# Performance work log

Measured on AMD Instinct MI355X. Metric: run time of the kernel, lower is better.

## Reference

```python
"""Hybrid bidirectional encoder layer: Griffin-style parallel branches (LongNet dilated sliding-window attention with T5 relative bias, and order-2 bidirectional Hyena long convolution), Mamba-style SiLU gate paths, per-channel sigmoid merge gates, one output projection and Gemma-2 sandwich RMSNorm.

Inputs: x_prompt (BATCH, SEQ, D_MODEL), x_sample (DEC_BATCH, DEC_SEQ, D_MODEL), shared weights.
Outputs: (y_prompt (BATCH, SEQ, D_MODEL), y_sample (DEC_BATCH, DEC_SEQ, D_MODEL)).
"""
import math
import jax, jax.numpy as jnp
from jax import lax
import numpy as np

D_MODEL = 1024
BATCH = 2
SEQ = 8192
DEPTH = 1
DEC_BATCH = 4
DEC_SEQ = 4096

EPS = 1e-6
HEAD_DIM = 64
ATTN_GROUPS = ((128, 1), (512, 4), (2048, 16))
N_GROUPS = 3
HEADS_PER_GROUP = D_MODEL // 128
N_ATTN_HEADS = N_GROUPS * HEADS_PER_GROUP
ATTN_QKV_WIDTH = N_ATTN_HEADS * HEAD_DIM
ATTN_WIDTH = HEADS_PER_GROUP * HEAD_DIM
HYENA_WIDTH = D_MODEL
HYENA_ORDER = 2
SHORT_CONV = 3
FILTER_EMB = 33
N_BANDS = (FILTER_EMB - 1) // 2
FILTER_HIDDEN = 64
DECAY_TARGET = 1e-2
FAST_DECAY_PCT = 0.3
SLOW_DECAY_PCT = 1.5
NUM_BUCKETS = 32
MAX_DISTANCE = 1024
NEG_INF = -1e30
IN_SIZES = (ATTN_QKV_WIDTH, ATTN_QKV_WIDTH, ATTN_QKV_WIDTH, ATTN_WIDTH, 3 * HYENA_WIDTH, HYENA_WIDTH, 2 * D_MODEL)
IN_WIDTH = 3 * ATTN_QKV_WIDTH + ATTN_WIDTH + 4 * HYENA_WIDTH + 2 * D_MODEL


def _split_points():
    return [int(c) for c in np.cumsum(IN_SIZES)[:-1]]


def _rms_norm(x, g):
    xf = x.astype(jnp.float32)
    y = xf * lax.rsqrt(jnp.mean(xf * xf, axis=-1, keepdims=True) + EPS)
    return (y * g.astype(jnp.float32)).astype(x.dtype)


def _t5_bucket(rel):
    half = NUM_BUCKETS // 2
    max_exact = half // 2
    n = jnp.abs(rel)
    nf = jnp.maximum(n, 1).astype(jnp.float32)
    large = max_exact + (jnp.log(nf / max_exact) / math.log(MAX_DISTANCE / max_exact) * (half - max_exact)).astype(jnp.int32)
    large = jnp.minimum(large, half - 1)
    return jnp.where(rel > 0, half, 0) + jnp.where(n < max_exact, n, large)


def _dilated_window_attention(q, k, v, bias_table, window, dilation):
    b, s, h, hd = q.shape
    r = dilation
    blk = window // (2 * dilation)
    lr = s // r
    nb = -(-lr // blk)
    lp = nb * blk

    def to_sub(t):
        t = t.reshape(b, lr, r, h, hd).transpose(0, 2, 1, 3, 4)
        return jnp.pad(t, ((0, 0), (0, 0), (0, lp - lr), (0, 0), (0, 0)))

    def neighbours(t):
        t = jnp.pad(t, ((0, 0), (0, 0), (blk, blk), (0, 0), (0, 0))).reshape(b, r, nb + 2, blk, h, hd)
        return jnp.concatenate([t[:, :, :-2], t[:, :, 1:-1], t[:, :, 2:]], axis=3)

    qb = to_sub(q).reshape(b, r, nb, blk, h, hd).astype(jnp.float32)
    kb = neighbours(to_sub(k)).astype(jnp.float32)
    vb = neighbours(to_sub(v)).astype(jnp.float32)
    qi = jnp.arange(blk)[:, None]
    kj = jnp.arange(3 * blk)[None, :] - blk
    delta = kj - qi
    bias = bias_table.astype(jnp.float32)[_t5_bucket(delta * r)].transpose(2, 0, 1)
    key_sub = jnp.arange(nb)[:, None, None] * blk + kj[None]
    valid = (jnp.abs(delta) <= blk)[None] & (key_sub >= 0) & (key_sub < lr)
    logits = jnp.einsum('brnqhd,brnkhd->brnhqk', qb, kb) * (hd ** -0.5) + bias
    logits = jnp.where(valid[:, None], logits, NEG_INF)
    m = jnp.max(logits, axis=-1, keepdims=True)
    p = jnp.exp(logits - m)
    den = jnp.sum(p, axis=-1)
    o = jnp.einsum('brnhqk,brnkhd->brnqhd', p, vb) / jnp.swapaxes(den, -1, -2)[..., None]
    lse = m[..., 0] + jnp.log(den)
    o = o.reshape(b, r, lp, h, hd)[:, :, :lr].transpose(0, 2, 1, 3, 4).reshape(b, s, h, hd)
    lse = jnp.swapaxes(lse, -1, -2).reshape(b, r, lp, h)[:, :, :lr].transpose(0, 2, 1, 3).reshape(b, s, h)
    return o, lse


def _hyena_filters(length, w1, b1, w2, b2, w3, b3, w4, freq):
    f32 = jnp.float32
    t = jnp.linspace(0.0, 1.0, length, dtype=f32)[:, None]
    ang = (2.0 * math.pi / length) * jnp.arange(length, dtype=f32)[:, None]
    bands = jnp.linspace(1e-4, N_BANDS - 1, N_BANDS, dtype=f32)[None]
    z = jnp.concatenate([t, jnp.cos(ang * bands), -jnp.sin(ang * bands)], axis=-1)
    fr = freq.astype(f32)
    hdn = jnp.sin(fr * (z @ w1.astype(f32) + b1.astype(f32)))
    hdn = jnp.sin(fr * (hdn @ w2.astype(f32) + b2.astype(f32)))
    hdn = jnp.sin(fr * (hdn @ w3.astype(f32) + b3.astype(f32)))
    filt = hdn @ w4.astype(f32)
    max_decay = math.log(DECAY_TARGET) / FAST_DECAY_PCT
    min_decay = math.log(DECAY_TARGET) / SLOW_DECAY_PCT
    deltas = jnp.abs(jnp.linspace(min_decay, max_decay, HYENA_WIDTH, dtype=f32))
    decay = jnp.exp(-t * deltas[None])
    return filt.reshape(length, HYENA_ORDER, 2, HYENA_WIDTH) * decay[:, None, None]


def _long_conv(z, h_fwd, h_bwd, skip):
    length = z.shape[1]
    c = z.shape[-1]
    kcirc = jnp.concatenate([h_fwd, jnp.zeros((1, c), jnp.float32), h_bwd[:0:-1]], axis=0)
    zf = z.astype(jnp.float32)
    spec = jnp.fft.rfft(zf, n=2 * length, axis=1) * jnp.fft.rfft(kcirc, axis=0)[None]
    y = jnp.fft.irfft(spec, n=2 * length, axis=1)[:, :length]
    return y + zf * skip.astype(jnp.float32)


def _layer(x, rel_bias, pre_g, post_g, w_in, conv_w, conv_b, fw1, fb1, fw2, fb2, fw3, fb3, fw4, ffreq, skip, w_br_a, w_br_h, w_out):
    b, s, _ = x.shape
    f32 = jnp.float32
    hn = _rms_norm(x, pre_g)
    proj = jnp.einsum('bsd,de->bse', hn, w_in)
    q, k, v, gate_a, u_hy, gate_h, merge = jnp.split(proj, _split_points(), axis=-1)
    q = q.reshape(b, s, N_GROUPS, HEADS_PER_GROUP, HEAD_DIM)
    k = k.reshape(b, s, N_GROUPS, HEADS_PER_GROUP, HEAD_DIM)
    v = v.reshape(b, s, N_GROUPS, HEADS_PER_GROUP, HEAD_DIM)

    outs, lses = [], []
    for g, (window, dilation) in enumerate(ATTN_GROUPS):
        o_g, lse_g = _dilated_window_attention(q[:, :, g], k[:, :, g], v[:, :, g], rel_bias[:, g * HEADS_PER_GROUP:(g + 1) * HEADS_PER_GROUP], window, dilation)
        outs.append(o_g)
        lses.append(lse_g)
    wts = jax.nn.softmax(jnp.stack(lses), axis=0)
    attn = jnp.einsum('gbsh,gbshd->bshd', wts, jnp.stack(outs)).reshape(b, s, ATTN_WIDTH).astype(x.dtype)
    attn_branch = jnp.einsum('bse,ed->bsd', attn * jax.nn.silu(gate_a), w_br_a)

    up = jnp.pad(u_hy, ((0, 0), (1, 1), (0, 0)))
    u_c = up[:, :-2] * conv_w[0] + up[:, 1:-1] * conv_w[1] + up[:, 2:] * conv_w[2] + conv_b
    hv, hx1, hx2 = jnp.split(u_c, 3, axis=-1)
    filt = _hyena_filters(s, fw1, fb1, fw2, fb2, fw3, fb3, fw4, ffreq)
    zz = hx1.astype(f32) * _long_conv(hv, filt[:, 0, 0], filt[:, 0, 1], skip[0])
    zz = hx2.astype(f32) * _long_conv(zz, filt[:, 1, 0], filt[:, 1, 1], skip[1])
    hy = zz.astype(x.dtype)
    hy_branch = jnp.einsum('bse,ed->bsd', hy * jax.nn.silu(gate_h), w_br_h)

    g_a, g_h = jnp.split(merge, 2, axis=-1)
    merged = jax.nn.sigmoid(g_a) * attn_branch + jax.nn.sigmoid(g_h) * hy_branch
    out = jnp.einsum('bsd,de->bse', merged, w_out)
    return x + _rms_norm(out, post_g)


def setup_inputs(seed: int = 0) -> dict:
    key = jax.random.key(seed)
    ks = jax.random.split(key, 20)

    def nrm(k, shape, scale):
        return scale * jax.random.normal(k, shape, jnp.float32)

    D, L = D_MODEL, DEPTH
    return {
        'x_prompt': nrm(ks[0], (BATCH, SEQ, D), 1.0),
        'x_sample': nrm(ks[1], (DEC_BATCH, DEC_SEQ, D), 1.0),
        'rel_bias': nrm(ks[2], (NUM_BUCKETS, N_ATTN_HEADS), 0.2),
        'pre_norm_g': 1.0 + nrm(ks[3], (L, D), 0.1),
        'post_norm_g': 1.0 + nrm(ks[4], (L, D), 0.1),
        'w_in': nrm(ks[5], (L, D, IN_WIDTH), D ** -0.5),
        'conv_w': nrm(ks[6], (L, SHORT_CONV, 3 * HYENA_WIDTH), SHORT_CONV ** -0.5),
        'conv_b': nrm(ks[7], (L, 3 * HYENA_WIDTH), 0.02),
        'filt_w1': nrm(ks[8], (L, FILTER_EMB, FILTER_HIDDEN), FILTER_EMB ** -0.5),
        'filt_b1': nrm(ks[9], (L, FILTER_HIDDEN), 0.1),
        'filt_w2': nrm(ks[10], (L, FILTER_HIDDEN, FILTER_HIDDEN), FILTER_HIDDEN ** -0.5),
        'filt_b2': nrm(ks[11], (L, FILTER_HIDDEN), 0.1),
        'filt_w3': nrm(ks[12], (L, FILTER_HIDDEN, FILTER_HIDDEN), FILTER_HIDDEN ** -0.5),
        'filt_b3': nrm(ks[13], (L, FILTER_HIDDEN), 0.1),
        'filt_w4': nrm(ks[14], (L, FILTER_HIDDEN, HYENA_ORDER * 2 * HYENA_WIDTH), 0.05 * FILTER_HIDDEN ** -0.5),
        'filt_freq': 1.0 + nrm(ks[15], (L, FILTER_HIDDEN), 0.1),
        'hyena_skip': nrm(ks[16], (L, HYENA_ORDER, HYENA_WIDTH), 1.0),
        'w_branch_a': nrm(ks[17], (L, ATTN_WIDTH, D), ATTN_WIDTH ** -0.5),
        'w_branch_h': nrm(ks[18], (L, HYENA_WIDTH, D), HYENA_WIDTH ** -0.5),
        'w_out': nrm(ks[19], (L, D, D), D ** -0.5),
    }


def reference(x_prompt, x_sample, rel_bias, pre_norm_g, post_norm_g, w_in, conv_w, conv_b, filt_w1, filt_b1, filt_w2, filt_b2, filt_w3, filt_b3, filt_w4, filt_freq, hyena_skip, w_branch_a, w_branch_h, w_out):
    def run(x):
        for l in range(DEPTH):
            x = _layer(x, rel_bias, pre_norm_g[l], post_norm_g[l], w_in[l], conv_w[l], conv_b[l], filt_w1[l], filt_b1[l], filt_w2[l], filt_b2[l], filt_w3[l], filt_b3[l], filt_w4[l], filt_freq[l], hyena_skip[l], w_branch_a[l], w_branch_h[l], w_out[l])
        return x

    y_prompt = run(x_prompt)
    y_sample = run(x_sample)
    return (y_prompt, y_sample)
```

## Files before the change

kernel.hip:

```cpp
#include <hip/hip_runtime.h>
#include <hip/hip_cooperative_groups.h>
#include <cstdio>
#include <cstdint>
namespace cg = cooperative_groups;

#define GAS __attribute__((address_space(1)))
#define LAS __attribute__((address_space(3)))
typedef unsigned short bf16;
typedef short bf16x8 __attribute__((ext_vector_type(8)));
typedef short s16x4 __attribute__((ext_vector_type(4)));
typedef float f32x4 __attribute__((ext_vector_type(4)));
typedef unsigned u32x4 __attribute__((ext_vector_type(4)));
typedef unsigned u32x2 __attribute__((ext_vector_type(2)));

constexpr int NWAVES = 8, NTHREADS = 512;
constexpr int LDS_BYTES = 147456;
constexpr int RING_BYTES = 131072;
constexpr int MISC_OFF = RING_BYTES + 320;
constexpr int HY_W4_OFF = RING_BYTES + 2048;
constexpr int DM = 1024, MTOK = 32768, HTOK = 16384;
constexpr float EPS = 1e-6f;
constexpr size_t MiB = (size_t)1 << 20;
constexpr size_t WS_CTL = 0, WS_WT = 1 * MiB, WS_WBA = 23 * MiB, WS_WBH = 24 * MiB, WS_WO = 26 * MiB, WS_HDN = 28 * MiB, WS_BT = 31 * MiB, WS_XN = 32 * MiB, WS_R = 96 * MiB;
constexpr size_t R_QK = 0, R_VT = 96 * MiB, R_GA = 144 * MiB;
// ... 268 lines not shown
        __builtin_amdgcn_global_load_lds((const unsigned*)((const char*)(gbase) + (size_t)((unsigned)_R * (ld) + (unsigned)(_C * 2))), (LAS unsigned*)(lds + (bufoff) + ldsw + _i * 8192), 16, 0, 0); } } while (0)
#define RA 0
#define RB 1
#define PG8_LDA(dst, b, h) do { _Pragma("unroll") for (int m = 0; m < 4; ++m) _Pragma("unroll") for (int k = 0; k < 2; ++k) dst[m][k] = *(const LAS bf16x8*)(lds + PG8_SA(b, h) + aoff + m * 2048 + k * 1024); } while (0)
#define PG8_LDB(dst, b, h) do { _Pragma("unroll") for (int n = 0; n < 2; ++n) _Pragma("unroll") for (int k = 0; k < 2; ++k) dst[n][k] = *(const LAS bf16x8*)(lds + PG8_SB(b, h) + boff + n * 2048 + k * 1024); } while (0)
#define PG8_MMA(ai, bj, At, Bt) do { __builtin_amdgcn_s_setprio(1); _Pragma("unroll") for (int m = 0; m < 4; ++m) _Pragma("unroll") for (int n = 0; n < 2; ++n) _Pragma("unroll") for (int k = 0; k < 2; ++k) \
        acc[ai][bj][m][n] = __builtin_amdgcn_mfma_f32_16x16x32_bf16(Bt[n][k], At[m][k], acc[ai][bj][m][n], 0, 0, 0); __builtin_amdgcn_s_setprio(0); } while (0)
#define PG8_WAIT_V(n) asm volatile("s_waitcnt vmcnt(" #n ")" ::: "memory")
#define PG8_WAIT_L(n) asm volatile("s_waitcnt lgkmcnt(" #n ")" ::: "memory")
#define PG8_BAR __builtin_amdgcn_s_barrier()
#define PG8_SCHED __builtin_amdgcn_sched_barrier(0)
    int ui = 0;
    const char* cA; const char* cB; unsigned clda, cldb; int nt;
    { GUnit u0; if (!gemm_next(P, ph, hf, 0, c, G, u0)) return; cA = u0.A; cB = u0.B; clda = u0.lda; cldb = u0.ldb; nt = u0.nt; }
    f32x4 acc[2][2][4][2];
#pragma unroll
    for (int a = 0; a < 2; ++a)
#pragma unroll
        for (int b = 0; b < 2; ++b)
#pragma unroll
            for (int m = 0; m < 4; ++m)
#pragma unroll
                for (int n = 0; n < 2; ++n) acc[a][b][m][n] = (f32x4){0.f, 0.f, 0.f, 0.f};
    bf16x8 At[4][2], B0[2][2], B1[2][2];
    const size_t kstep = 128;
    {
        const size_t hA = (size_t)HALF * clda, hB = (size_t)HALF * cldb;
        PG8_STAGE(PG8_SB(0, 0), cB, cldb, RB); PG8_STAGE(PG8_SB(0, 1), cB + hB, cldb, RB); PG8_STAGE(PG8_SA(0, 0), cA, clda, RA); PG8_STAGE(PG8_SA(0, 1), cA + hA, clda, RA);
        if (wr == 1) PG8_BAR;
        PG8_WAIT_V(2); PG8_BAR;
        PG8_STAGE(PG8_SB(1, 0), cB + kstep, cldb, RB); PG8_STAGE(PG8_SA(1, 0), cA + kstep, clda, RA); PG8_STAGE(PG8_SB(1, 1), cB + hB + kstep, cldb, RB);
        PG8_WAIT_V(6); PG8_BAR;
    }
    for (;;) {
        bool has_next = false; const char* nA = cA; const char* nB = cB; unsigned nlda = clda, nldb = cldb; int nnt = nt;
        const size_t hA = (size_t)HALF * clda;
        for (int t = 0; t < nt; t += 2) {
            const bool last = (t == nt - 2);
            if (last) { GUnit un; has_next = gemm_next(P, ph, hf, ui + 1, c, G, un); if (has_next) { nA = un.A; nB = un.B; nlda = un.lda; nldb = un.ldb; nnt = un.nt; } }
            const char* a1 = cA + (size_t)(t + 1) * kstep;
            const char* a2 = last ? nA : cA + (size_t)(t + 2) * kstep; const char* b2 = last ? nB : cB + (size_t)(t + 2) * kstep;
            const unsigned lda2 = last ? nlda : clda, ldb2 = last ? nldb : cldb; const size_t hA2 = (size_t)HALF * lda2, hB2 = (size_t)HALF * ldb2;
            const char* a3 = a2 + kstep; const char* b3 = b2 + kstep;
            PG8_LDB(B0, 0, 0); PG8_LDB(B1, 0, 1); PG8_SCHED; PG8_LDA(At, 0, 0); PG8_STAGE(PG8_SA(1, 1), a1 + hA, clda, RA);
            PG8_WAIT_V(8); PG8_WAIT_L(0); PG8_BAR; PG8_MMA(0, 0, At, B0); PG8_MMA(0, 1, At, B1); PG8_BAR; PG8_SCHED;
            PG8_LDA(At, 0, 1); PG8_STAGE(PG8_SB(0, 0), b2, ldb2, RB); PG8_STAGE(PG8_SB(0, 1), b2 + hB2, ldb2, RB); PG8_STAGE(PG8_SA(0, 0), a2, lda2, RA);
            PG8_WAIT_V(8); PG8_WAIT_L(0); PG8_BAR; PG8_MMA(1, 0, At, B0); PG8_MMA(1, 1, At, B1); PG8_BAR; PG8_SCHED;
            PG8_LDB(B0, 1, 0); PG8_LDB(B1, 1, 1); PG8_SCHED; PG8_LDA(At, 1, 0); PG8_STAGE(PG8_SA(0, 1), a2 + hA2, lda2, RA);
            PG8_WAIT_V(8); PG8_WAIT_L(0); PG8_BAR; PG8_MMA(0, 0, At, B0); PG8_MMA(0, 1, At, B1); PG8_BAR; PG8_SCHED;
            PG8_LDA(At, 1, 1); PG8_STAGE(PG8_SB(1, 0), b3, ldb2, RB); PG8_STAGE(PG8_SB(1, 1), b3 + hB2, ldb2, RB); PG8_STAGE(PG8_SA(1, 0), a3, lda2, RA);
            PG8_WAIT_V(8); PG8_WAIT_L(0); PG8_BAR; PG8_MMA(1, 0, At, B0); PG8_MMA(1, 1, At, B1); PG8_BAR; PG8_SCHED;
        }
        if (wr == 0) PG8_BAR;
        { GUnit ue; (void)gemm_next(P, ph, hf, ui, c, G, ue); gemm_epi(acc, ue, wr, wc, fr, fq); }
        if (!has_next) break;
#pragma unroll
        for (int a = 0; a < 2; ++a)
#pragma unroll
            for (int b = 0; b < 2; ++b)
#pragma unroll
                for (int m = 0; m < 4; ++m)
#pragma unroll
                    for (int n = 0; n < 2; ++n) acc[a][b][m][n] = (f32x4){0.f, 0.f, 0.f, 0.f};
        cA = nA; cB = nB; clda = nlda; cldb = nldb; nt = nnt; ++ui;
        if (wr == 1) PG8_BAR;
    }
    PG8_WAIT_V(0);
    PG8_BAR;
#undef PG8_SA
#undef PG8_SB
#undef PG8_STAGE
#undef RA
#undef RB
#undef PG8_LDA
#undef PG8_LDB
#undef PG8_MMA
#undef PG8_WAIT_V
#undef PG8_WAIT_L
#undef PG8_BAR
#undef PG8_SCHED
}
}

__device__ __forceinline__ void p0_transpose_item(const float* W, int ldw, int c0, int ncols, int K, bf16* WT, int row_off, LAS float* scr, int item, int lane) {
    const int nblk = ncols / 32, kb = item / nblk, nb = item % nblk, k0 = 64 * kb, n0 = 32 * nb;
#pragma unroll 8
    for (int i = 0; i < 32; ++i) { const int kk = 2 * i + (lane >> 5); scr[kk * 33 + (lane & 31)] = W[(size_t)(k0 + kk) * ldw + c0 + n0 + (lane & 31)]; }
    LDS_WAIT(); asm volatile("" ::: "memory");
    const int c = lane & 7;
#pragma unroll
    for (int j = 0; j < 4; ++j) { const int n = (lane >> 3) + 8 * j; const LAS float* s = scr + (8 * c) * 33 + n;
        u32x4 o; o.x = pk2(s[0 * 33], s[1 * 33]); o.y = pk2(s[2 * 33], s[3 * 33]); o.z = pk2(s[4 * 33], s[5 * 33]); o.w = pk2(s[6 * 33], s[7 * 33]);
        *(u32x4*)(WT + (size_t)(row_off + n0 + n) * K + k0 + 8 * c) = o; }
    LDS_WAIT(); asm volatile("" ::: "memory");
}
__device__ __forceinline__ float rdlane(float v, int l) { return __builtin_bit_cast(float, __builtin_amdgcn_readlane(__builtin_bit_cast(int, v), l)); }

__device__ __forceinline__ void p0_prologue(const Args& P, LAS unsigned char* lds, int vcu, int G, int wave, int lane) {
    LAS float* scr = (LAS float*)(lds + wave * 16384);
    const int gw = vcu * NWAVES + wave, NGW = G * NWAVES;
    unsigned char* ws = P.ws;
    constexpr int IT_BLK = 16 * 16;
    constexpr int NIT = 22 * IT_BLK + (512 / 64) * (1024 / 32) + 2 * (1024 / 64) * (1024 / 32);
    for (int it = gw; it < NIT; it += NGW) {
        int r = it;
        if (r < 22 * IT_BLK) { const int b = r / IT_BLK; r -= b * IT_BLK;
            const int src = (b == 0) ? 0 : (b == 1) ? 3 : (b == 2) ? 1 : (b == 3) ? 4 : (b == 4) ? 2 : (b == 5) ? 5 : (b == 6) ? 9 : (b == 7) ? 6 : (b == 8) ? 7 : (b == 9) ? 8 : b;
            p0_transpose_item(P.w_in, 11264, src * 512, 512, 1024, (bf16*)(ws + WS_WT), b * 512, scr, r, lane); continue; }
        r -= 22 * IT_BLK;
        if (r < 256) { p0_transpose_item(P.wba, 1024, 0, 1024, 512, (bf16*)(ws + WS_WBA), 0, scr, r, lane); continue; }
        r -= 256;
        if (r < 512) { p0_transpose_item(P.wbh, 1024, 0, 1024, 1024, (bf16*)(ws + WS_WBH), 0, scr, r, lane); continue; }
        r -= 512;
        p0_transpose_item(P.wout, 1024, 0, 1024, 1024, (bf16*)(ws + WS_WO), 0, scr, r, lane);
    }
    {
        f32x4 g4[4];
#pragma unroll
        for (int j = 0; j < 4; ++j) g4[j] = ((const f32x4*)P.pre_g)[lane + 64 * j];
        for (int m = gw; m < MTOK; m += NGW) {
            const float* xrow = (m < HTOK) ? P.xp + (size_t)m * DM : P.xs + (size_t)(m - HTOK) * DM;
            const f32x4* xr = (const f32x4*)xrow + lane;
            f32x4 v[4]; float s = 0.f;
#pragma unroll
            for (int j = 0; j < 4; ++j) { v[j] = xr[64 * j]; s += (v[j].x * v[j].x + v[j].y * v[j].y) + (v[j].z * v[j].z + v[j].w * v[j].w); }
            const float rstd = 1.0f / sqrtf(wave_sum(s) * (1.f / DM) + EPS);
            unsigned long long* o8 = (unsigned long long*)((bf16*)(ws + WS_XN) + (size_t)m * DM) + lane;
#pragma unroll
            for (int j = 0; j < 4; ++j) o8[64 * j] = (unsigned long long)pk2(v[j].x * rstd * g4[j].x, v[j].y * rstd * g4[j].y) | ((unsigned long long)pk2(v[j].z * rstd * g4[j].z, v[j].w * rstd * g4[j].w) << 32);
        }
    }
    {
        const float fr = P.ffreq[lane], b1 = P.fb1[lane], b2 = P.fb2[lane], b3 = P.fb3[lane];
        for (int row = gw; row < 12288; row += NGW) {
            const int Lf = (row < 8192) ? 8192 : 4096, t = (row < 8192) ? row : row - 8192;
            const float tt = (float)t * (1.0f / (float)(Lf - 1));
            const float ang = (6.283185307179586f / (float)Lf) * (float)t;
            const int k = (lane >= 17) ? lane - 17 : lane - 1;
            const float band = 1e-4f + (float)(k & 15) * ((15.0f - 1e-4f) / 15.0f);
            const float a = ang * band;
            float z = (lane == 0) ? tt : ((lane <= 16) ? cosf(a) : -sinf(a));
            float acc = b1;
#pragma unroll
            for (int i = 0; i < 33; ++i) acc += rdlane(z, i) * P.fw1[i * 64 + lane];
            float h = sinf(fr * acc);
            acc = b2;
#pragma unroll 16
            for (int i = 0; i < 64; ++i) acc += rdlane(h, i) * P.fw2[i * 64 + lane];
            h = sinf(fr * acc);
            acc = b3;
#pragma unroll 16
            for (int i = 0; i < 64; ++i) acc += rdlane(h, i) * P.fw3[i * 64 + lane];
            h = sinf(fr * acc);
            ((float*)(ws + WS_HDN))[(size_t)row * 64 + lane] = h;
        }
    }
    {
        float* BT = (float*)(ws + WS_BT);
        for (int e = gw * 64 + lane; e < 3 * 8 * 129; e += NGW * 64) {
            const int g = e / (8 * 129), h = (e / 129) % 8, dd = e % 129;
            const int r = (g == 0) ? 1 : (g == 1 ? 4 : 16);
            const int rel = (dd - 64) * r; const int n = rel < 0 ? -rel : rel;
            const float nf = (float)(n > 1 ? n : 1);
            int large = 8 + (int)(logf(nf / 8.0f) / 4.852030263919617f * 8.0f);
            large = large < 15 ? large : 15;
            const int bucket = (rel > 0 ? 16 : 0) + (n < 8 ? n : large);
            BT[e] = P.rel_bias[bucket * 24 + g * 8 + h];
        }
    }
}

constexpr int AT_OB = 0, AT_LSE = 98304, AT_BT = 98304 + 3072;
__device__ __forceinline__ void attn_unit(const Args& P, LAS unsigned char* lds, int hf, int ch, int h, int tid, int wave, int lane) {
    const int S = hf ? 4096 : 8192, tps = S / 256, seq = ch / tps, T0 = (ch % tps) * 256, hs = seq * S;
    unsigned char* R = P.ws + WS_R;
    const bf16* QK = (const bf16*)(R + R_QK); const bf16* VT = (const bf16*)(R + R_VT); const bf16* GA = (const bf16*)(R + R_GA);
    bf16* AS = (bf16*)((unsigned char*)P.out + (size_t)hf * 64 * MiB + O_AS);
    LAS float* BTL = (LAS float*)(lds + AT_BT); LAS float* LSE = (LAS float*)(lds + AT_LSE);
    const float* BT = (const float*)(P.ws + WS_BT);
    if (tid < 3 * 129) { const int g = tid / 129, dd = tid % 129; BTL[g * 132 + dd] = BT[(g * 8 + h) * 129 + dd]; }
    __syncthreads();
    const int a = lane & 15, gq = lane >> 4;
    for (int wt = wave; wt < 48; wt += 8) {
        const int g = wt >> 4, j = wt & 15;
        const int r = (g == 0) ? 1 : (g == 1 ? 4 : 16);
        const int c = (g == 0) ? 0 : (g == 1 ? (j & 3) : j);
        const int i0 = (g == 0) ? (T0 + 16 * j) : (g == 1 ? (T0 / 4 + 16 * (j >> 2)) : (T0 / 16));
        const int lr = S / r;
        const bf16* qk_g = QK + g * 1024 + h * 64 + 8 * gq;
        const bf16* qp = qk_g + (size_t)(hs + (i0 + a) * r + c) * 3072;
        const bf16x8 q0 = *(const bf16x8*)qp, q1 = *(const bf16x8*)(qp + 32);
        f32x4 s[9];
#pragma unroll
        for (int kt = 0; kt < 9; ++kt) {
            int ki = i0 - 64 + 16 * kt + a; ki = ki < 0 ? 0 : (ki > lr - 1 ? lr - 1 : ki);
            const bf16* kp = qk_g + 512 + (size_t)(hs + ki * r + c) * 3072;
            const bf16x8 k0 = *(const bf16x8*)kp, k1 = *(const bf16x8*)(kp + 32);
            f32x4 z = {0.f, 0.f, 0.f, 0.f};
            z = __builtin_amdgcn_mfma_f32_16x16x32_bf16(k0, q0, z, 0, 0, 0);
            s[kt] = __builtin_amdgcn_mfma_f32_16x16x32_bf16(k1, q1, z, 0, 0, 0);
        }
        float mx = -1e30f;
#pragma unroll
        for (int kt = 0; kt < 9; ++kt)
#pragma unroll
            for (int rg = 0; rg < 4; ++rg) {
                const int kk = 16 * kt + 4 * gq + rg, dd = kk - a, ki = i0 - 64 + kk;
                const bool ok = (dd >= 0) && (dd <= 128) && (ki >= 0) && (ki < lr);
                const float v = ok ? s[kt][rg] + BTL[g * 132 + (dd < 0 ? 0 : (dd > 128 ? 128 : dd))] : -1e30f;
                s[kt][rg] = v; mx = fmaxf(mx, v);
            }
        mx = fmaxf(mx, __shfl_xor(mx, 16)); mx = fmaxf(mx, __shfl_xor(mx, 32));
        float ls = 0.f;
#pragma unroll
        for (int kt = 0; kt < 9; ++kt)
#pragma unroll
            for (int rg = 0; rg < 4; ++rg) { const float p = __expf(s[kt][rg] - mx); s[kt][rg] = p; ls += p; }
        ls += __shfl_xor(ls, 16); ls += __shfl_xor(ls, 32);
        f32x4 o[4];
#pragma unroll
        for (int dt = 0; dt < 4; ++dt) o[dt] = (f32x4){0.f, 0.f, 0.f, 0.f};
        const bf16* vt_g = VT + (size_t)(g * 512 + h * 64 + a) * HTOK + hs + c * lr;
#pragma unroll
        for (int pp = 0; pp < 5; ++pp) {
            const int kt0 = 2 * pp, kt1 = 2 * pp + 1;
            bf16x8 pf;
            { const unsigned w0 = pk2(s[kt0][0], s[kt0][1]), w1 = pk2(s[kt0][2], s[kt0][3]);
              unsigned w2 = 0u, w3 = 0u; if (kt1 < 9) { w2 = pk2(s[kt1 < 9 ? kt1 : 8][0], s[kt1 < 9 ? kt1 : 8][1]); w3 = pk2(s[kt1 < 9 ? kt1 : 8][2], s[kt1 < 9 ? kt1 : 8][3]); }
              const u32x4 pw = {w0, w1, w2, w3}; pf = __builtin_bit_cast(bf16x8, pw); }
            int ks0 = i0 - 64 + 16 * kt0 + 4 * gq; ks0 = ks0 < 0 ? 0 : (ks0 > lr - 4 ? lr - 4 : ks0);
            int ks1 = i0 - 64 + 16 * kt1 + 4 * gq; ks1 = ks1 < 0 ? 0 : (ks1 > lr - 4 ? lr - 4 : ks1);
#pragma unroll
            for (int dt = 0; dt < 4; ++dt) {
                const bf16* vp = vt_g + (size_t)(16 * dt) * HTOK;
                const u32x2 va = *(const u32x2*)(vp + ks0);
                u32x2 vb = {0u, 0u}; if (kt1 < 9) vb = *(const u32x2*)(vp + ks1);
                const u32x4 vw = {va.x, va.y, vb.x, vb.y};
                o[dt] = __builtin_amdgcn_mfma_f32_16x16x32_bf16(__builtin_bit_cast(bf16x8, vw), pf, o[dt], 0, 0, 0);
            }
        }
        const float inv = 1.0f / ls;
        const int tl = (i0 + a) * r + c - T0;
#pragma unroll
        for (int dt = 0; dt < 4; ++dt) {
            const u32x2 w = {pk2(o[dt][0] * inv, o[dt][1] * inv), pk2(o[dt][2] * inv, o[dt][3] * inv)};
            *(LAS u32x2*)(lds + AT_OB + ((g * 256 + tl) * 64 + 16 * dt + 4 * gq) * 2) = w;
        }
        if (gq == 0) LSE[g * 256 + tl] = mx + __logf(ls);
    }
    __syncthreads();
    for (int it = tid; it < 2048; it += NTHREADS) {
        const int tl = it >> 3, ck = it & 7;
        const float l0 = LSE[tl], l1 = LSE[256 + tl], l2 = LSE[512 + tl];
        const float m = fmaxf(l0, fmaxf(l1, l2));
        float w0 = __expf(l0 - m), w1 = __expf(l1 - m), w2 = __expf(l2 - m);
        const float iw = 1.0f / (w0 + w1 + w2); w0 *= iw; w1 *= iw; w2 *= iw;
        const u32x4 a0 = *(const LAS u32x4*)(lds + AT_OB + ((0 * 256 + tl) * 64 + 8 * ck) * 2);
        const u32x4 a1 = *(const LAS u32x4*)(lds + AT_OB + ((1 * 256 + tl) * 64 + 8 * ck) * 2);
        const u32x4 a2 = *(const LAS u32x4*)(lds + AT_OB + ((2 * 256 + tl) * 64 + 8 * ck) * 2);
        const size_t row = (size_t)(hs + T0 + tl);
        const u32x4 gv = *(const u32x4*)(GA + row * 512 + h * 64 + 8 * ck);
        u32x4 ov;
#define AT_MIX(F) pk2((w0 * bflo(a0.F) + w1 * bflo(a1.F) + w2 * bflo(a2.F)) * bflo(gv.F), (w0 * bfhi(a0.F) + w1 * bfhi(a1.F) + w2 * bfhi(a2.F)) * bfhi(gv.F))
        ov.x = AT_MIX(x); ov.y = AT_MIX(y); ov.z = AT_MIX(z); ov.w = AT_MIX(w);
#undef AT_MIX
        *(u32x4*)(AS + row * 512 + h * 64 + 8 * ck) = ov;
    }
    __syncthreads();
}

__device__ __forceinline__ void fft16k(LAS FC* Dd, int log2n, int tid) {
    FC v[32];
    fft_pass_load<16>(Dd, log2n, 0, tid, v); __syncthreads(); fft_pass_store<16>(Dd, log2n, 0, tid, v); __syncthreads();
    fft_pass_load<16>(Dd, log2n, 4, tid, v); __syncthreads(); fft_pass_store<16>(Dd, log2n, 4, tid, v); __syncthreads();
    fft_pass_load<16>(Dd, log2n, 8, tid, v); __syncthreads(); fft_pass_store<16>(Dd, log2n, 8, tid, v); __syncthreads();
    if (log2n == 14) { fft_pass_load<4>(Dd, log2n, 12, tid, v); __syncthreads(); fft_pass_store<4>(Dd, log2n, 12, tid, v); __syncthreads(); }
    else             { fft_pass_load<2>(Dd, log2n, 12, tid, v); __syncthreads(); fft_pass_store<2>(Dd, log2n, 12, tid, v); __syncthreads(); }
}
__device__ __forceinline__ float sconv(const bf16* row, int t, int Ls, float w0, float w1, float w2, float b) {
    const float um = (t > 0) ? bf2f(row[t - 1]) : 0.f, u0 = bf2f(row[t]), up = (t < Ls - 1) ? bf2f(row[t + 1]) : 0.f;
    return um * w0 + u0 * w1 + up * w2 + b;
}
__device__ __forceinline__ void hyena_unit(const Args& P, LAS unsigned char* lds, int hf, int c, int tid) {
    const int Ls = hf ? 4096 : 8192, log2n = hf ? 13 : 14, N = 2 * Ls;
    LAS FC* Dd = (LAS FC*)lds;
    LAS float* W4L = (LAS float*)(lds + HY_W4_OFF);
    unsigned char* R = P.ws + WS_R;
    const bf16* U = (const bf16*)(R + R_U); const bf16* GH = (const bf16*)(R + R_HS); bf16* HS2 = (bf16*)((unsigned char*)P.out + (size_t)hf * 64 * MiB + O_HST);
    FC* Xs = (FC*)(R + R_XS) + (size_t)blockIdx.x * 16384;
    FC* ZZ = (FC*)((unsigned char*)P.out + (size_t)hf * 64 * MiB + O_ZZ) + (size_t)blockIdx.x * 8192;
    const float* hdn = (const float*)(P.ws + WS_HDN) + (hf ? (size_t)8192 * 64 : 0);
    if (tid < 256) { const int q = tid & 3, qs = (q == 1) ? 2 : (q == 2 ? 1 : q); W4L[tid] = P.fw4[(size_t)(tid >> 2) * 4096 + qs * 1024 + c]; }
    __syncthreads();
    {
        const float delta = fabsf(-3.0701134573253945f + (float)c * ((-15.350567286626973f + 3.0701134573253945f) / 1023.0f));
        asm volatile("" : "+v"(tid));
        unsigned wb = HY_W4_OFF; asm volatile("" : "+v"(wb));
#pragma unroll 1
        for (int t = tid; t < Ls; t += NTHREADS) {
            asm volatile("" ::: "memory");
            const f32x4* hr = (const f32x4*)(hdn + (size_t)t * 64);
            FC af = {0.f, 0.f}, ab = {0.f, 0.f};
#pragma unroll 4
            for (int j4 = 0; j4 < 16; ++j4) {
                const f32x4 hv = hr[j4];
#pragma unroll
                for (int jj = 0; jj < 4; ++jj) { const f32x4 w = *(const LAS f32x4*)(lds + wb + (j4 * 4 + jj) * 16);
                    const FC wf = {w.x, w.y}, wk = {w.z, w.w}; const float hs_ = hv[jj]; af += wf * hs_; ab += wk * hs_; }
            }
            const float dec = expf(-((float)t * (1.0f / (float)(Ls - 1))) * delta);
            Dd[fft_swz(t)] = af * dec;
            if (t >= 1) Dd[fft_swz(N - t)] = ab * dec;
        }
        if (tid == 0) { FC z; z.x = 0.f; z.y = 0.f; Dd[fft_swz(Ls)] = z; }
        if (hf) for (int e = tid; e < 8192; e += NTHREADS) { FC z; z.x = 0.f; z.y = 0.f; Dd[fft_swz(8192 + e)] = z; }
    }
    __syncthreads();
    fft16k(Dd, log2n, tid);
    asm volatile("" : "+v"(tid));
    for (int f = tid; f < N; f += NTHREADS) Xs[f] = Dd[fft_swz(f)];
    __syncthreads();
    const float* cw = P.conv_w; const float* cb = P.conv_b;
    const float wv0 = cw[c], wv1 = cw[3072 + c], wv2 = cw[6144 + c], bv = cb[c];
    const float wa0 = cw[1024 + c], wa1 = cw[3072 + 1024 + c], wa2 = cw[6144 + 1024 + c], ba = cb[1024 + c];
    const float wb0 = cw[2048 + c], wb1 = cw[3072 + 2048 + c], wb2 = cw[6144 + 2048 + c], bb = cb[2048 + c];
    const float sk1 = P.skip[c], sk2 = P.skip[1024 + c];
    const bf16* Uv = U + (size_t)c * HTOK; const bf16* Ua = U + (size_t)(1024 + c) * HTOK; const bf16* Ub = U + (size_t)(2048 + c) * HTOK;
    const bf16* Gc = GH + (size_t)c * HTOK; bf16* Hc = HS2 + (size_t)c * HTOK;
    const float invN = 1.0f / (float)N;
    asm volatile("" : "+v"(tid));
#pragma unroll 2
    for (int k = 0; k < 16; ++k) { const int e = tid + 512 * k, bp = e / Ls, t = e - bp * Ls;
        FC z; z.x = sconv(Uv + (size_t)(2 * bp) * Ls, t, Ls, wv0, wv1, wv2, bv); z.y = sconv(Uv + (size_t)(2 * bp + 1) * Ls, t, Ls, wv0, wv1, wv2, bv);
        Dd[fft_swz(bp * N + t)] = z; FC zero; zero.x = 0.f; zero.y = 0.f; Dd[fft_swz(bp * N + Ls + t)] = zero; }
    __syncthreads();
#pragma unroll 1
    for (int ord = 0; ord < 2; ++ord) {
        fft16k(Dd, log2n, tid);
        asm volatile("" : "+v"(tid));
#pragma unroll 2
        for (int idx = tid; idx < 16384; idx += NTHREADS) {
            const int f = idx & (N - 1);
            const FC x1 = Xs[f], x2 = Xs[(N - f) & (N - 1)];
            FC Kf;
            if (ord == 0) { Kf.x = 0.5f * (x1.x + x2.x); Kf.y = 0.5f * (x1.y - x2.y); }
            else { Kf.x = 0.5f * (x1.y + x2.y); Kf.y = -0.5f * (x1.x - x2.x); }
            Kf.x *= invN; Kf.y *= invN;
            const FC zv = Dd[fft_swz(idx)];
            FC y; y.x = zv.x * Kf.x - zv.y * Kf.y; y.y = -(zv.x * Kf.y + zv.y * Kf.x);
            Dd[fft_swz(idx)] = y;
        }
        __syncthreads();
        fft16k(Dd, log2n, tid);
        asm volatile("" : "+v"(tid));
        if (ord == 0) {
#pragma unroll 2
            for (int k = 0; k < 16; ++k) { const int e = tid + 512 * k, bp = e / Ls, t = e - bp * Ls;
                const FC yv = Dd[fft_swz(bp * N + t)];
                const bf16* r0 = Uv + (size_t)(2 * bp) * Ls; const bf16* r1 = Uv + (size_t)(2 * bp + 1) * Ls;
                const float z0 = sconv(r0, t, Ls, wv0, wv1, wv2, bv), z1 = sconv(r1, t, Ls, wv0, wv1, wv2, bv);
                const float x0 = sconv(Ua + (size_t)(2 * bp) * Ls, t, Ls, wa0, wa1, wa2, ba), x1 = sconv(Ua + (size_t)(2 * bp + 1) * Ls, t, Ls, wa0, wa1, wa2, ba);
                FC q; q.x = x0 * (yv.x + sk1 * z0); q.y = x1 * (-yv.y + sk1 * z1);
                ZZ[e] = q; Dd[fft_swz(bp * N + t)] = q; FC zero; zero.x = 0.f; zero.y = 0.f; Dd[fft_swz(bp * N + Ls + t)] = zero; }
            __syncthreads();
        } else {
#pragma unroll 2
            for (int k = 0; k < 16; ++k) { const int e = tid + 512 * k, bp = e / Ls, t = e - bp * Ls;
                const FC yv = Dd[fft_swz(bp * N + t)]; const FC zq = ZZ[e];
                const float x0 = sconv(Ub + (size_t)(2 * bp) * Ls, t, Ls, wb0, wb1, wb2, bb), x1 = sconv(Ub + (size_t)(2 * bp + 1) * Ls, t, Ls, wb0, wb1, wb2, bb);
                const float h0 = x0 * (yv.x + sk2 * zq.x), h1 = x1 * (-yv.y + sk2 * zq.y);
                const size_t i0_ = (size_t)(2 * bp) * Ls + t, i1_ = (size_t)(2 * bp + 1) * Ls + t;
                Hc[i0_] = (bf16)f2bf(h0 * bf2f(Gc[i0_])); Hc[i1_] = (bf16)f2bf(h1 * bf2f(Gc[i1_])); }
            __syncthreads();
        }
    }
}

__device__ __forceinline__ void transpose_phase(const Args& P, LAS unsigned char* lds, int hf, int vcu, int G, int tid) {
    const bf16* HS = (const bf16*)((unsigned char*)P.out + (size_t)hf * 64 * MiB + O_HST);
    bf16* HST = (bf16*)(P.ws + WS_R + R_HS);
    LAS bf16* T = (LAS bf16*)lds;
    for (int tile = vcu; tile < 16 * 64; tile += G) {
        const int cb = tile >> 6, tb = tile & 63;
#pragma unroll
        for (int ps = 0; ps < 4; ++ps) { const int rw = (tid >> 5) + 16 * ps, pc = tid & 31;
            const u32x4 v = *(const u32x4*)(HS + (size_t)(cb * 64 + rw) * HTOK + tb * 256 + pc * 8);
            const unsigned w[4] = {v.x, v.y, v.z, v.w};
#pragma unroll
            for (int e = 0; e < 4; ++e) { T[(pc * 8 + 2 * e) * 72 + rw] = (bf16)(w[e] & 0xffffu); T[(pc * 8 + 2 * e + 1) * 72 + rw] = (bf16)(w[e] >> 16); } }
        __syncthreads();
#pragma unroll
        for (int ps = 0; ps < 4; ++ps) { const int it = tid + 512 * ps, tk = it >> 3, ck = it & 7;
            const u32x4 v = *(const LAS u32x4*)(T + tk * 72 + ck * 8);
            *(u32x4*)(HST + (size_t)(tb * 256 + tk) * 1024 + cb * 64 + ck * 8) = v; }
        __syncthreads();
    }
}

__device__ __forceinline__ void norm_phase(const Args& P, int hf, int vcu, int G, int wave, int lane) {
    const bf16* OUT = (const bf16*)(P.ws + WS_R + R_OUT);
    const float* x = hf ? P.xs : P.xp; float* y = P.out + (size_t)hf * HTOK * DM;
    const int gw = vcu * NWAVES + wave, NGW = G * NWAVES;
    f32x4 g4[4];
#pragma unroll
    for (int j = 0; j < 4; ++j) g4[j] = ((const f32x4*)P.post_g)[lane + 64 * j];
    for (int m = gw; m < HTOK; m += NGW) {
        const u32x2* orow = (const u32x2*)(OUT + (size_t)m * DM) + lane;
        f32x4 v[4]; float s = 0.f;
#pragma unroll
        for (int j = 0; j < 4; ++j) { const u32x2 w = orow[64 * j]; v[j] = (f32x4){bflo(w.x), bfhi(w.x), bflo(w.y), bfhi(w.y)}; s += (v[j].x * v[j].x + v[j].y * v[j].y) + (v[j].z * v[j].z + v[j].w * v[j].w); }
        const float rstd = 1.0f / sqrtf(wave_sum(s) * (1.f / DM) + EPS);
        const f32x4* xr = (const f32x4*)(x + (size_t)m * DM) + lane; f32x4* yr = (f32x4*)(y + (size_t)m * DM) + lane;
#pragma unroll
        for (int j = 0; j < 4; ++j) { const f32x4 xv = xr[64 * j]; yr[64 * j] = xv + v[j] * rstd * g4[j]; }
    }
}

__global__ void __launch_bounds__(NTHREADS, 2) mk_fwd(const Args P) {
    extern __shared__ __attribute__((aligned(16))) unsigned char lds_raw[];
    cg::grid_group grid = cg::this_grid();
    LAS unsigned char* lds = (LAS unsigned char*)lds_raw;
    volatile LAS unsigned* MISC = (volatile LAS unsigned*)(lds + MISC_OFF);
    const int tid = threadIdx.x, lane = tid & 63, wave = __builtin_amdgcn_readfirstlane(tid >> 6);
    const int G = gridDim.x, bx = blockIdx.x;
    const int vcu = (G % 8 == 0) ? (bx % 8) * (G / 8) + bx / 8 : bx;
    for (int u = tid; u < (LDS_BYTES - RING_BYTES) / 4; u += NTHREADS) ((LAS unsigned*)(lds + RING_BYTES))[u] = 0u;
    __syncthreads();
    XcdBarrier bar = xcd_barrier_post((unsigned*)(P.ws + WS_CTL) + 4096, MISC + 8);
#ifndef NO_P0
    p0_prologue(P, lds, vcu, G, wave, lane);
#ifdef REP_P0
    __syncthreads(); p0_prologue(P, lds, vcu, G, wave, lane);
#endif
#endif
    grid.sync();
    int rep = 0; (void)rep;
#pragma unroll 1
    for (int hf = 0; hf < 2; ++hf) {
#pragma unroll 1
        for (int ph = 1; ph <= 8; ++ph) {
            int tq = threadIdx.x; asm volatile("" : "+v"(tq));
            const int lq = tq & 63, wq = __builtin_amdgcn_readfirstlane(tq >> 6);
            if (ph == 1 || ph == 3 || ph == 6 || ph == 7) {
#ifndef NO_GEMM
                pg8::gemm_phase(lds, P, ph, hf, bx, G);
#endif
            } else if (ph == 2) {
#ifndef NO_ATTN
                for (int u = bx; u < 512; u += G) attn_unit(P, lds, hf, u >> 3, u & 7, tq, wq, lq);
#endif
            } else if (ph == 4) {
#ifndef NO_HY
                for (int c = bx; c < 1024; c += G) hyena_unit(P, lds, hf, c, tq);
#endif
            } else if (ph == 5) {
                transpose_phase(P, lds, hf, vcu, G, tq);
            } else {
                norm_phase(P, hf, vcu, G, wq, lq);
            }
            if (!(hf == 1 && ph == 8)) xcd_barrier(bar);
#ifdef REP_PH
            if (ph == REP_PH && rep == 0) { rep = 1; --ph; } else rep = 0;
#endif
        }
    }
}

extern "C" void kernel_launch(void* const* d_in, const int* in_sizes, int n_in, void* d_out, int out_size, void* d_ws, size_t ws_size, hipStream_t stream) {
    static int grid = 0;
    if (grid == 0) {
        int dev = 0, cus = 0, per_cu = 0;
        (void)hipGetDevice(&dev);
        (void)hipDeviceGetAttribute(&cus, hipDeviceAttributeMultiprocessorCount, dev);
        (void)hipFuncSetAttribute((const void*)mk_fwd, hipFuncAttributeMaxDynamicSharedMemorySize, LDS_BYTES);
        (void)hipOccupancyMaxActiveBlocksPerMultiprocessor(&per_cu, (const void*)mk_fwd, NTHREADS, LDS_BYTES);
        (void)hipGetLastError();
        grid = cus;
        if (per_cu < 1 || n_in != 20 || ws_size < 256 * MiB) { fprintf(stderr, "kernel_launch: per_cu %d n_in %d ws %zu: unsupported\n", per_cu, n_in, ws_size); grid = -1; }
    }
    if (grid < 0) return;
    (void)hipMemsetAsync(d_ws, 0, 1u << 20, stream);
    Args a{};
    { const float** f = (const float**)&a; for (int i = 0; i < 20; ++i) f[i] = (const float*)d_in[i]; }
    a.out = (float*)d_out; a.ws = (unsigned char*)d_ws;
    void* kargs[] = {&a};
    hipError_t e = hipLaunchCooperativeKernel((const void*)mk_fwd, dim3(grid), dim3(NTHREADS), kargs, LDS_BYTES, stream);
    if (e != hipSuccess) fprintf(stderr, "cooperative launch failed: %s (grid %d)\n", hipGetErrorString(e), grid);
}
```

Measured before the change: 3.651 ms.

## Compute Hyena filter projection with split-bf16 MFMA and vectorize conv gating

The per-channel filter projection (hidden x fw4) moves from a scalar FP32 dot-product loop to bf16 MFMA 16x16x32. Hidden activations and weights are each stored as hi/lo bf16 pairs, and three product terms are summed to keep near-FP32 accuracy. The short-conv and gating loops now handle two timesteps per thread with packed 32-bit loads and stores, and some loops get larger unroll factors. This cuts scalar ALU and memory-instruction overhead inside the per-channel Hyena unit. In exchange, filter values carry a small error from the split-bf16 scheme, and the hidden-state workspace layout changes.

```diff
diff --git a/kernel.hip b/kernel.hip
--- a/kernel.hip
+++ b/kernel.hip
@@ -444,7 +444,8 @@
 #pragma unroll 16
             for (int i = 0; i < 64; ++i) acc += rdlane(h, i) * P.fw3[i * 64 + lane];
             h = sinf(fr * acc);
-            ((float*)(ws + WS_HDN))[(size_t)row * 64 + lane] = h;
+            { const unsigned hi = f2bf(h); const float lo = h - bf2f(hi);
+              ((bf16*)(ws + WS_HDN))[(size_t)row * 64 + lane] = (bf16)hi; ((bf16*)(ws + WS_HDN) + (size_t)12288 * 64)[(size_t)row * 64 + lane] = (bf16)f2bf(lo); }
         }
     }
     {
@@ -569,47 +570,67 @@
     if (log2n == 14) { fft_pass_load<4>(Dd, log2n, 12, tid, v); __syncthreads(); fft_pass_store<4>(Dd, log2n, 12, tid, v); __syncthreads(); }
     else             { fft_pass_load<2>(Dd, log2n, 12, tid, v); __syncthreads(); fft_pass_store<2>(Dd, log2n, 12, tid, v); __syncthreads(); }
 }
-__device__ __forceinline__ float sconv(const bf16* row, int t, int Ls, float w0, float w1, float w2, float b) {
-    const float um = (t > 0) ? bf2f(row[t - 1]) : 0.f, u0 = bf2f(row[t]), up = (t < Ls - 1) ? bf2f(row[t + 1]) : 0.f;
-    return um * w0 + u0 * w1 + up * w2 + b;
+struct SC2 { unsigned wp, wc, wn; };
+__device__ __forceinline__ SC2 sc_load(const bf16* row, int t, int Ls) {
+    SC2 s; const unsigned* p = (const unsigned*)(row + t);
+    s.wc = p[0]; s.wp = (t >= 2) ? p[-1] : 0u; s.wn = (t + 2 < Ls) ? p[1] : 0u; return s;
+}
+__device__ __forceinline__ FC sc_eval(const SC2& s, float w0, float w1, float w2, float b) {
+    const float um = bfhi(s.wp), u0 = bflo(s.wc), u1 = bfhi(s.wc), u2 = bflo(s.wn);
+    FC r; r.x = um * w0 + u0 * w1 + u1 * w2 + b; r.y = u0 * w0 + u1 * w1 + u2 * w2 + b; return r;
 }
 __device__ __forceinline__ void hyena_unit(const Args& P, LAS unsigned char* lds, int hf, int c, int tid) {
     const int Ls = hf ? 4096 : 8192, log2n = hf ? 13 : 14, N = 2 * Ls;
     LAS FC* Dd = (LAS FC*)lds;
-    LAS float* W4L = (LAS float*)(lds + HY_W4_OFF);
+    LAS float* Df = (LAS float*)lds;
     unsigned char* R = P.ws + WS_R;
     const bf16* U = (const bf16*)(R + R_U); const bf16* GH = (const bf16*)(R + R_HS); bf16* HS2 = (bf16*)((unsigned char*)P.out + (size_t)hf * 64 * MiB + O_HST);
     FC* Xs = (FC*)(R + R_XS) + (size_t)blockIdx.x * 16384;
     FC* ZZ = (FC*)((unsigned char*)P.out + (size_t)hf * 64 * MiB + O_ZZ) + (size_t)blockIdx.x * 8192;
-    const float* hdn = (const float*)(P.ws + WS_HDN) + (hf ? (size_t)8192 * 64 : 0);
-    if (tid < 256) { const int q = tid & 3, qs = (q == 1) ? 2 : (q == 2 ? 1 : q); W4L[tid] = P.fw4[(size_t)(tid >> 2) * 4096 + qs * 1024 + c]; }
-    __syncthreads();
+    const bf16* HDH = (const bf16*)(P.ws + WS_HDN) + (hf ? (size_t)8192 * 64 : 0); const bf16* HDL = HDH + (size_t)12288 * 64;
+    asm volatile("" : "+v"(tid));
     {
+        const int lane = tid & 63, wave = __builtin_amdgcn_readfirstlane(tid >> 6), col = lane & 15, kq = lane >> 4;
+        if (tid == 0) { FC z = {0.f, 0.f}; Dd[fft_swz(Ls)] = z; }
+        if (hf) for (int e = tid; e < 8192; e += NTHREADS) { FC z = {0.f, 0.f}; Dd[fft_swz(8192 + e)] = z; }
+        bf16x8 Bh[2], Bl[2];
+#pragma unroll
+        for (int s = 0; s < 2; ++s) { unsigned hw[4], lw[4];
+#pragma unroll
+            for (int i2 = 0; i2 < 4; ++i2) { float w[2];
+#pragma unroll
+                for (int e = 0; e < 2; ++e) { const int j = 32 * s + 8 * kq + 2 * i2 + e; w[e] = (col < 4) ? P.fw4[(size_t)j * 4096 + col * 1024 + c] : 0.f; }
+                const unsigned h0 = f2bf(w[0]), h1 = f2bf(w[1]); hw[i2] = h0 | (h1 << 16); lw[i2] = pk2(w[0] - bf2f(h0), w[1] - bf2f(h1)); }
+            const u32x4 hv = {hw[0], hw[1], hw[2], hw[3]}, lv = {lw[0], lw[1], lw[2], lw[3]};
+            Bh[s] = __builtin_bit_cast(bf16x8, hv); Bl[s] = __builtin_bit_cast(bf16x8, lv); }
         const float delta = fabsf(-3.0701134573253945f + (float)c * ((-15.350567286626973f + 3.0701134573253945f) / 1023.0f));
-        asm volatile("" : "+v"(tid));
-        unsigned wb = HY_W4_OFF; asm volatile("" : "+v"(wb));
-#pragma unroll 1
-        for (int t = tid; t < Ls; t += NTHREADS) {
-            asm volatile("" ::: "memory");
-            const f32x4* hr = (const f32x4*)(hdn + (size_t)t * 64);
-            FC af = {0.f, 0.f}, ab = {0.f, 0.f};
-#pragma unroll 4
-            for (int j4 = 0; j4 < 16; ++j4) {
-                const f32x4 hv = hr[j4];
-#pragma unroll
-                for (int jj = 0; jj < 4; ++jj) { const f32x4 w = *(const LAS f32x4*)(lds + wb + (j4 * 4 + jj) * 16);
-                    const FC wf = {w.x, w.y}, wk = {w.z, w.w}; const float hs_ = hv[jj]; af += wf * hs_; ab += wk * hs_; }
+        const float tsc = -delta * (1.0f / (float)(Ls - 1));
+        const int ntile = Ls / 16;
+#pragma unroll 2
+        for (int tile = wave; tile < ntile; tile += NWAVES) {
+            const int t0 = tile * 16;
+            const bf16* ah = HDH + (size_t)(t0 + col) * 64 + 8 * kq; const bf16* al = HDL + (size_t)(t0 + col) * 64 + 8 * kq;
+            const bf16x8 ah0 = *(const bf16x8*)ah, ah1 = *(const bf16x8*)(ah + 32), al0 = *(const bf16x8*)al, al1 = *(const bf16x8*)(al + 32);
+            f32x4 d = {0.f, 0.f, 0.f, 0.f};
+            d = __builtin_amdgcn_mfma_f32_16x16x32_bf16(ah0, Bh[0], d, 0, 0, 0);
+            d = __builtin_amdgcn_mfma_f32_16x16x32_bf16(ah1, Bh[1], d, 0, 0, 0);
+            d = __builtin_amdgcn_mfma_f32_16x16x32_bf16(al0, Bh[0], d, 0, 0, 0);
+            d = __builtin_amdgcn_mfma_f32_16x16x32_bf16(al1, Bh[1], d, 0, 0, 0);
+            d = __builtin_amdgcn_mfma_f32_16x16x32_bf16(ah0, Bl[0], d, 0, 0, 0);
+            d = __builtin_amdgcn_mfma_f32_16x16x32_bf16(ah1, Bl[1], d, 0, 0, 0);
+            if (col < 4) {
+#pragma unroll
+                for (int rg = 0; rg < 4; ++rg) { const int t = t0 + 4 * kq + rg;
+                    const float val = d[rg] * __expf((float)t * tsc);
+                    const int idx = (col & 1) ? (N - t) : t;
+                    if (!((col & 1) && t == 0)) Df[2 * fft_swz(idx) + (col >> 1)] = val; }
             }
-            const float dec = expf(-((float)t * (1.0f / (float)(Ls - 1))) * delta);
-            Dd[fft_swz(t)] = af * dec;
-            if (t >= 1) Dd[fft_swz(N - t)] = ab * dec;
-        }
-        if (tid == 0) { FC z; z.x = 0.f; z.y = 0.f; Dd[fft_swz(Ls)] = z; }
-        if (hf) for (int e = tid; e < 8192; e += NTHREADS) { FC z; z.x = 0.f; z.y = 0.f; Dd[fft_swz(8192 + e)] = z; }
+        }
     }
     __syncthreads();
     fft16k(Dd, log2n, tid);
     asm volatile("" : "+v"(tid));
+#pragma unroll 8
     for (int f = tid; f < N; f += NTHREADS) Xs[f] = Dd[fft_swz(f)];
     __syncthreads();
     const float* cw = P.conv_w; const float* cb = P.conv_b;
@@ -620,17 +641,21 @@
     const bf16* Uv = U + (size_t)c * HTOK; const bf16* Ua = U + (size_t)(1024 + c) * HTOK; const bf16* Ub = U + (size_t)(2048 + c) * HTOK;
     const bf16* Gc = GH + (size_t)c * HTOK; bf16* Hc = HS2 + (size_t)c * HTOK;
     const float invN = 1.0f / (float)N;
+    const FC zero = {0.f, 0.f};
     asm volatile("" : "+v"(tid));
-#pragma unroll 2
-    for (int k = 0; k < 16; ++k) { const int e = tid + 512 * k, bp = e / Ls, t = e - bp * Ls;
-        FC z; z.x = sconv(Uv + (size_t)(2 * bp) * Ls, t, Ls, wv0, wv1, wv2, bv); z.y = sconv(Uv + (size_t)(2 * bp + 1) * Ls, t, Ls, wv0, wv1, wv2, bv);
-        Dd[fft_swz(bp * N + t)] = z; FC zero; zero.x = 0.f; zero.y = 0.f; Dd[fft_swz(bp * N + Ls + t)] = zero; }
+#pragma unroll 4
+    for (int k = 0; k < 8; ++k) { const int e = 2 * (tid + 512 * k), bp = e / Ls, t = e - bp * Ls;
+        const SC2 s0 = sc_load(Uv + (size_t)(2 * bp) * Ls, t, Ls), s1 = sc_load(Uv + (size_t)(2 * bp + 1) * Ls, t, Ls);
+        const FC z0 = sc_eval(s0, wv0, wv1, wv2, bv), z1 = sc_eval(s1, wv0, wv1, wv2, bv);
+        const int ix = bp * N + t;
+        FC a = {z0.x, z1.x}, b = {z0.y, z1.y};
+        Dd[fft_swz(ix)] = a; Dd[fft_swz(ix + 1)] = b; Dd[fft_swz(ix + Ls)] = zero; Dd[fft_swz(ix + Ls + 1)] = zero; }
     __syncthreads();
 #pragma unroll 1
     for (int ord = 0; ord < 2; ++ord) {
         fft16k(Dd, log2n, tid);
         asm volatile("" : "+v"(tid));
-#pragma unroll 2
+#pragma unroll 8
         for (int idx = tid; idx < 16384; idx += NTHREADS) {
             const int f = idx & (N - 1);
             const FC x1 = Xs[f], x2 = Xs[(N - f) & (N - 1)];
@@ -647,22 +672,28 @@
         asm volatile("" : "+v"(tid));
         if (ord == 0) {
 #pragma unroll 2
-            for (int k = 0; k < 16; ++k) { const int e = tid + 512 * k, bp = e / Ls, t = e - bp * Ls;
-                const FC yv = Dd[fft_swz(bp * N + t)];
-                const bf16* r0 = Uv + (size_t)(2 * bp) * Ls; const bf16* r1 = Uv + (size_t)(2 * bp + 1) * Ls;
-                const float z0 = sconv(r0, t, Ls, wv0, wv1, wv2, bv), z1 = sconv(r1, t, Ls, wv0, wv1, wv2, bv);
-                const float x0 = sconv(Ua + (size_t)(2 * bp) * Ls, t, Ls, wa0, wa1, wa2, ba), x1 = sconv(Ua + (size_t)(2 * bp + 1) * Ls, t, Ls, wa0, wa1, wa2, ba);
-                FC q; q.x = x0 * (yv.x + sk1 * z0); q.y = x1 * (-yv.y + sk1 * z1);
-                ZZ[e] = q; Dd[fft_swz(bp * N + t)] = q; FC zero; zero.x = 0.f; zero.y = 0.f; Dd[fft_swz(bp * N + Ls + t)] = zero; }
+            for (int k = 0; k < 8; ++k) { const int e = 2 * (tid + 512 * k), bp = e / Ls, t = e - bp * Ls;
+                const size_t r0 = (size_t)(2 * bp) * Ls, r1 = (size_t)(2 * bp + 1) * Ls;
+                const SC2 sv0 = sc_load(Uv + r0, t, Ls), sv1 = sc_load(Uv + r1, t, Ls), sa0 = sc_load(Ua + r0, t, Ls), sa1 = sc_load(Ua + r1, t, Ls);
+                const int ix = bp * N + t;
+                const FC ya = Dd[fft_swz(ix)], yb = Dd[fft_swz(ix + 1)];
+                const FC z0 = sc_eval(sv0, wv0, wv1, wv2, bv), z1 = sc_eval(sv1, wv0, wv1, wv2, bv), x0 = sc_eval(sa0, wa0, wa1, wa2, ba), x1 = sc_eval(sa1, wa0, wa1, wa2, ba);
+                FC qa, qb; qa.x = x0.x * (ya.x + sk1 * z0.x); qa.y = x1.x * (-ya.y + sk1 * z1.x); qb.x = x0.y * (yb.x + sk1 * z0.y); qb.y = x1.y * (-yb.y + sk1 * z1.y);
+                const f32x4 zq = {qa.x, qa.y, qb.x, qb.y}; *(f32x4*)(ZZ + e) = zq;
+                Dd[fft_swz(ix)] = qa; Dd[fft_swz(ix + 1)] = qb; Dd[fft_swz(ix + Ls)] = zero; Dd[fft_swz(ix + Ls + 1)] = zero; }
             __syncthreads();
         } else {
 #pragma unroll 2
-            for (int k = 0; k < 16; ++k) { const int e = tid + 512 * k, bp = e / Ls, t = e - bp * Ls;
-                const FC yv = Dd[fft_swz(bp * N + t)]; const FC zq = ZZ[e];
-                const float x0 = sconv(Ub + (size_t)(2 * bp) * Ls, t, Ls, wb0, wb1, wb2, bb), x1 = sconv(Ub + (size_t)(2 * bp + 1) * Ls, t, Ls, wb0, wb1, wb2, bb);
-                const float h0 = x0 * (yv.x + sk2 * zq.x), h1 = x1 * (-yv.y + sk2 * zq.y);
-                const size_t i0_ = (size_t)(2 * bp) * Ls + t, i1_ = (size_t)(2 * bp + 1) * Ls + t;
-                Hc[i0_] = (bf16)f2bf(h0 * bf2f(Gc[i0_])); Hc[i1_] = (bf16)f2bf(h1 * bf2f(Gc[i1_])); }
+            for (int k = 0; k < 8; ++k) { const int e = 2 * (tid + 512 * k), bp = e / Ls, t = e - bp * Ls;
+                const size_t r0 = (size_t)(2 * bp) * Ls, r1 = (size_t)(2 * bp + 1) * Ls;
+                const SC2 sb0 = sc_load(Ub + r0, t, Ls), sb1 = sc_load(Ub + r1, t, Ls);
+                const unsigned g0 = *(const unsigned*)(Gc + r0 + t), g1 = *(const unsigned*)(Gc + r1 + t);
+                const f32x4 zq = *(const f32x4*)(ZZ + e);
+                const int ix = bp * N + t;
+                const FC ya = Dd[fft_swz(ix)], yb = Dd[fft_swz(ix + 1)];
+                const FC x0 = sc_eval(sb0, wb0, wb1, wb2, bb), x1 = sc_eval(sb1, wb0, wb1, wb2, bb);
+                const float h00 = x0.x * (ya.x + sk2 * zq[0]), h10 = x1.x * (-ya.y + sk2 * zq[1]), h01 = x0.y * (yb.x + sk2 * zq[2]), h11 = x1.y * (-yb.y + sk2 * zq[3]);
+                *(unsigned*)(Hc + r0 + t) = pk2(h00 * bflo(g0), h01 * bfhi(g0)); *(unsigned*)(Hc + r1 + t) = pk2(h10 * bflo(g1), h11 * bfhi(g1)); }
             __syncthreads();
         }
     }
```

After: 3.323 ms. 1.1x faster.
